# Performance work log

Measured on AMD Instinct MI355X. Metric: run time of the kernel, lower is better.

## Reference

```python
"""Hybrid bidirectional encoder block (one macaron layer + final RMSNorm).

Per layer (pre-RMSNorm everywhere, plain residual adds):
  x = x + 1/2 * SwiGLU_1(RMSNorm(x))
  h = RMSNorm(x); p = h @ W_in  (single combined projection, columns partitioned)
      MLA head group    : q-latent | kv-latent | shared decoupled rotary key
      dilated head group: q | k | v
  x = x + W_out( concat[ RMSNorm_g(MLA(p)), RMSNorm_g(DilatedSWA(p)) ] )
  x = x + 1/2 * SwiGLU_2(RMSNorm(x))
y = RMSNorm(x)

Input  x: (BATCH, SEQ, D_MODEL) float32.  Output: (BATCH, SEQ, D_MODEL).
All per-layer parameters carry a leading DEPTH axis.
"""
import jax, jax.numpy as jnp
from jax import lax
import numpy as np

D_MODEL = 1024
BATCH = 32
SEQ = 2048
DEPTH = 1

D_MIX = D_MODEL
HEAD_DIM = 64
N_MLA_HEADS = D_MIX // 2 // HEAD_DIM
N_DIL_HEADS = D_MIX // 2 // HEAD_DIM
MLA_NOPE_DIM = HEAD_DIM
MLA_ROPE_DIM = HEAD_DIM // 2
MLA_V_DIM = HEAD_DIM
MLA_Q_LORA = 3 * D_MODEL // 8
MLA_KV_LORA = D_MODEL // 4
D_MLA_OUT = N_MLA_HEADS * MLA_V_DIM
D_DIL_OUT = N_DIL_HEADS * HEAD_DIM
D_IN_PROJ = MLA_Q_LORA + MLA_KV_LORA + MLA_ROPE_DIM + 3 * D_DIL_OUT
IN_SPLITS = (MLA_Q_LORA, MLA_Q_LORA + MLA_KV_LORA, MLA_Q_LORA + MLA_KV_LORA + MLA_ROPE_DIM)
DIL_PAIRS = ((128, 1), (512, 4), (2048, 16))
PARTIAL_ROT_DIM = HEAD_DIM // 4
ROPE_THETA = 500000.0
D_FF = ((8 * D_MODEL // 3 + 255) // 256) * 256
Q_BLOCK = 128
NORM_EPS = 1e-6
MASK_VALUE = -1e30


def rms_norm(x, g):
    xf = x.astype(jnp.float32)
    y = xf * lax.rsqrt(jnp.mean(xf * xf, axis=-1, keepdims=True) + NORM_EPS)
    return (y * g.astype(jnp.float32)).astype(x.dtype)


def swiglu(x, w_gate, w_up, w_down):
    return (jax.nn.silu(x @ w_gate) * (x @ w_up)) @ w_down


def rope_tables(seq, rot_dim, dtype):
    half = rot_dim // 2
    inv_freq = ROPE_THETA ** (-jnp.arange(half, dtype=jnp.float32) * (2.0 / rot_dim))
    ang = jnp.arange(seq, dtype=jnp.float32)[:, None] * inv_freq[None, :]
    return jnp.cos(ang).astype(dtype), jnp.sin(ang).astype(dtype)


def apply_rope(x, cos, sin):
    half = cos.shape[-1]
    c = cos[:, None, :]
    s = sin[:, None, :]
    x1 = x[..., :half]
    x2 = x[..., half:2 * half]
    return jnp.concatenate([x1 * c - x2 * s, x2 * c + x1 * s, x[..., 2 * half:]], axis=-1)


def dense_attention(q, k, v):
    b, s, h, dk = q.shape
    nb = s // Q_BLOCK
    scale = dk ** -0.5
    qb = q.reshape(b, nb, Q_BLOCK, h, dk).transpose(1, 0, 2, 3, 4)

    def one_block(qblk):
        sc = jnp.einsum('bqhd,bkhd->bhqk', qblk, k, preferred_element_type=jnp.float32) * scale
        p = jax.nn.softmax(sc, axis=-1)
        return jnp.einsum('bhqk,bkhd->bqhd', p.astype(v.dtype), v)

    out = lax.map(one_block, qb)
    return out.transpose(1, 0, 2, 3, 4).reshape(b, s, h, v.shape[-1])


def banded_attention(q, k, v, half):
    L, dh = q.shape[-2], q.shape[-1]
    lead = q.shape[:-2]
    blk = min(Q_BLOCK, L)
    nb = -(-L // blk)
    lp = nb * blk
    span = blk + 2 * half
    pad_lead = [(0, 0)] * len(lead)
    qp = jnp.pad(q, pad_lead + [(0, lp - L), (0, 0)])
    kp = jnp.pad(k, pad_lead + [(half, lp - L + half), (0, 0)])
    vp = jnp.pad(v, pad_lead + [(half, lp - L + half), (0, 0)])
    idx = np.arange(nb)[:, None] * blk + np.arange(span)[None, :]
    kb = jnp.take(kp, idx, axis=-2)
    vb = jnp.take(vp, idx, axis=-2)
    qb = qp.reshape(*lead, nb, blk, dh)
    sc = jnp.einsum('...nqd,...nkd->...nqk', qb, kb, preferred_element_type=jnp.float32) * (dh ** -0.5)
    key_pos = idx - half
    t = np.arange(span)[None, :]
    qi = np.arange(blk)[:, None]
    band = (t >= qi) & (t <= qi + 2 * half)
    valid = (key_pos >= 0) & (key_pos < L)
    mask = band[None, :, :] & valid[:, None, :]
    sc = jnp.where(mask, sc, MASK_VALUE)
    m = jnp.max(sc, axis=-1, keepdims=True)
    p = jnp.exp(sc - m)
    denom = jnp.sum(p, axis=-1, keepdims=True)
    o = jnp.einsum('...nqk,...nkd->...nqd', (p / denom).astype(v.dtype), vb)
    lse = (m + jnp.log(denom))[..., 0]
    o = o.reshape(*lead, lp, dh)[..., :L, :]
    lse = lse.reshape(*lead, lp)[..., :L]
    return o, lse


def dilated_attention(q, k, v):
    b, s, h, dh = q.shape
    outs, lses = [], []
    for window, dil in DIL_PAIRS:
        L = s // dil

        def strided(t):
            return t.reshape(b, L, dil, h, dh).transpose(0, 2, 3, 1, 4)

        o, lse = banded_attention(strided(q), strided(k), strided(v), window // (2 * dil))
        outs.append(o.transpose(0, 3, 1, 2, 4).reshape(b, s, h, dh))
        lses.append(lse.transpose(0, 3, 1, 2).reshape(b, s, h))
    w = jax.nn.softmax(jnp.stack(lses, axis=0), axis=0)
    return jnp.einsum('nbsh,nbshd->bshd', w.astype(q.dtype), jnp.stack(outs, axis=0))


def _dense(key, fan_in, fan_out):
    return jax.random.normal(key, (DEPTH, fan_in, fan_out), jnp.float32) * fan_in ** -0.5


def _gain(key, dim):
    return 1.0 + 0.02 * jax.random.normal(key, (DEPTH, dim), jnp.float32)


def setup_inputs(seed: int = 0) -> dict:
    key = jax.random.key(seed)
    ks = jax.random.split(key, 20)
    return {
        "x": jax.random.normal(ks[0], (BATCH, SEQ, D_MODEL), jnp.float32),
        "ffn1_norm": _gain(ks[1], D_MODEL),
        "ffn1_w_gate": _dense(ks[2], D_MODEL, D_FF),
        "ffn1_w_up": _dense(ks[3], D_MODEL, D_FF),
        "ffn1_w_down": _dense(ks[4], D_FF, D_MODEL),
        "mix_norm": _gain(ks[5], D_MODEL),
        "w_in": _dense(ks[6], D_MODEL, D_IN_PROJ),
        "mla_q_norm": _gain(ks[7], MLA_Q_LORA),
        "mla_w_uq": _dense(ks[8], MLA_Q_LORA, N_MLA_HEADS * (MLA_NOPE_DIM + MLA_ROPE_DIM)),
        "mla_kv_norm": _gain(ks[9], MLA_KV_LORA),
        "mla_w_ukv": _dense(ks[10], MLA_KV_LORA, N_MLA_HEADS * (MLA_NOPE_DIM + MLA_V_DIM)),
        "mla_out_norm": _gain(ks[11], D_MLA_OUT),
        "dil_out_norm": _gain(ks[12], D_DIL_OUT),
        "w_out": _dense(ks[13], D_MIX, D_MODEL),
        "ffn2_norm": _gain(ks[14], D_MODEL),
        "ffn2_w_gate": _dense(ks[15], D_MODEL, D_FF),
        "ffn2_w_up": _dense(ks[16], D_MODEL, D_FF),
        "ffn2_w_down": _dense(ks[17], D_FF, D_MODEL),
        "final_norm": 1.0 + 0.02 * jax.random.normal(ks[18], (D_MODEL,), jnp.float32),
    }


def reference(x, ffn1_norm, ffn1_w_gate, ffn1_w_up, ffn1_w_down, mix_norm, w_in,
              mla_q_norm, mla_w_uq, mla_kv_norm, mla_w_ukv, mla_out_norm, dil_out_norm,
              w_out, ffn2_norm, ffn2_w_gate, ffn2_w_up, ffn2_w_down, final_norm):
    b, s, _ = x.shape
    cos_p, sin_p = rope_tables(s, PARTIAL_ROT_DIM, x.dtype)
    cos_m, sin_m = rope_tables(s, MLA_ROPE_DIM, x.dtype)
    for l in range(DEPTH):
        x = x + 0.5 * swiglu(rms_norm(x, ffn1_norm[l]), ffn1_w_gate[l], ffn1_w_up[l], ffn1_w_down[l])

        h = rms_norm(x, mix_norm[l])
        proj = h @ w_in[l]
        c_q, c_kv, k_rope, qkv_dil = jnp.split(proj, IN_SPLITS, axis=-1)

        q = (rms_norm(c_q, mla_q_norm[l]) @ mla_w_uq[l]).reshape(b, s, N_MLA_HEADS, MLA_NOPE_DIM + MLA_ROPE_DIM)
        q_mla = jnp.concatenate([q[..., :MLA_NOPE_DIM], apply_rope(q[..., MLA_NOPE_DIM:], cos_m, sin_m)], axis=-1)
        kv = (rms_norm(c_kv, mla_kv_norm[l]) @ mla_w_ukv[l]).reshape(b, s, N_MLA_HEADS, MLA_NOPE_DIM + MLA_V_DIM)
        k_nope = kv[..., :MLA_NOPE_DIM]
        v_mla = kv[..., MLA_NOPE_DIM:]
        k_r = apply_rope(k_rope[:, :, None, :], cos_m, sin_m)
        k_mla = jnp.concatenate([k_nope, jnp.broadcast_to(k_r, (b, s, N_MLA_HEADS, MLA_ROPE_DIM))], axis=-1)
        o_mla = dense_attention(q_mla, k_mla, v_mla).reshape(b, s, D_MLA_OUT)

        qkv = qkv_dil.reshape(b, s, 3, N_DIL_HEADS, HEAD_DIM)
        q_d = apply_rope(qkv[:, :, 0], cos_p, sin_p)
        k_d = apply_rope(qkv[:, :, 1], cos_p, sin_p)
        v_d = qkv[:, :, 2]
        o_dil = dilated_attention(q_d, k_d, v_d).reshape(b, s, D_DIL_OUT)

        mixed = jnp.concatenate([rms_norm(o_mla, mla_out_norm[l]), rms_norm(o_dil, dil_out_norm[l])], axis=-1)
        x = x + mixed @ w_out[l]

        x = x + 0.5 * swiglu(rms_norm(x, ffn2_norm[l]), ffn2_w_gate[l], ffn2_w_up[l], ffn2_w_down[l])
    return rms_norm(x, final_norm)
```

## Files before the change

kernel.hip:

```cpp
#include <hip/hip_runtime.h>
#include <hip/hip_cooperative_groups.h>
#include <cmath>
#include <cstdio>
#include <cstdint>
namespace pg8 {
#define PG8_LAS __attribute__((address_space(3)))
typedef unsigned short bf16_t;
typedef short bf16x8 __attribute__((ext_vector_type(8)));
typedef float f32x4 __attribute__((ext_vector_type(4)));
typedef unsigned u32x4 __attribute__((ext_vector_type(4)));
constexpr int BM = 256, BK = 64, HALF = 128, HTB = HALF * BK * 2  , STAGE_BYTES = 8 * HTB, NXCD = 8, WGM = 8;

__host__ __device__ __forceinline__ int lds_byte(int r, int c) { const int st = (r >> 4) * 2 + (c >> 5), rr = r & 15, cc = c & 31, ob = rr * 64 + cc * 2; return st * 1024 + (ob ^ (((ob >> 9) & 1) << 5)); }
__host__ __device__ __forceinline__ void stage_rc(int b, int& R, int& C) { const int st = b / 1024, sb = b % 1024, swz = sb ^ (((sb >> 9) & 1) << 5); R = (st >> 1) * 16 + swz / 64; C = (st & 1) * 32 + (swz % 64) / 2; }
__host__ __device__ __forceinline__ int perm32(int rho) { const int n = rho >> 4, i = rho & 15; return 8 * (i >> 2) + 4 * n + (i & 3); }

struct Unit { int pm, pn; };
struct Gemm { const bf16_t* A; const bf16_t* Bt; int M, N, K; };

struct StaticOrder {
    int nM, nN, nwg, G, c;
    __host__ __device__ void init(int M, int N, int G_, int c_) { nM = M / BM; nN = N / BM; nwg = nM * nN; G = G_; c = c_; }
    __host__ __device__ bool next(int i, Unit& u) const {
        const long L = (long)i * G + c; if (L >= nwg) return false;
// ... 117 lines not shown
    if constexpr (Epi::AFTER_DRAIN) { E.fused(acc, cur, wr, wc, fr, fq, lds, wid, lane); S.done(cur); }
#undef PG8_SA
#undef PG8_SB
#undef PG8_STAGE
#undef PG8_LDA
#undef PG8_LDB
#undef PG8_MMA
#undef PG8_WAIT_V
#undef PG8_WAIT_L
#undef PG8_BAR
#undef PG8_SCHED
}
}

namespace cg = cooperative_groups;

#define LAS __attribute__((address_space(3)))
typedef unsigned short bf16_t;
typedef float f32x4 __attribute__((ext_vector_type(4)));
typedef float f32x16 __attribute__((ext_vector_type(16)));
typedef short bf16x8 __attribute__((ext_vector_type(8)));
typedef short s16x4 __attribute__((ext_vector_type(4)));
typedef unsigned u32x2 __attribute__((ext_vector_type(2)));
typedef unsigned u32x4 __attribute__((ext_vector_type(4)));
using pg8::Unit;
typedef float f32x2_t __attribute__((ext_vector_type(2))); typedef __bf16 bf16x2_t __attribute__((ext_vector_type(2)));
__device__ __forceinline__ unsigned cvt_pk_bf16(float lo, float hi) { const f32x2_t v = {lo, hi}; const bf16x2_t b = __builtin_convertvector(v, bf16x2_t); return __builtin_bit_cast(unsigned, b); }

constexpr int NT = 65536, SEQ = 2048, DM = 1024, FF = 2816, NWAVES = 8;
constexpr float EPS = 1e-6f, LOG2E = 1.4426950408889634f;
constexpr float QSCALE_D = 0.125f * LOG2E;
constexpr float QSCALE_M = 0.10206207261596577f * LOG2E;

constexpr size_t MiB = 1u << 20;
constexpr size_t WS_W1GU = 0, WS_W1D = 11 * MiB, WS_W2GU = 17 * MiB, WS_W2D = 28 * MiB, WS_WIN = 34 * MiB, WS_WUQ = 39 * MiB, WS_WUKV = 40 * MiB, WS_WOUT = 41 * MiB;
constexpr size_t WS_ROPE = 43 * MiB;
constexpr size_t WS_SS0 = 44 * MiB, WS_SS1 = 48 * MiB, WS_SS2 = 52 * MiB, WS_SS3 = 56 * MiB, WS_SSQ = 60 * MiB, WS_SSKV = 62 * MiB;
constexpr size_t WS_BAR = 63 * MiB;
constexpr size_t WS_XB = 64 * MiB;
constexpr size_t WS_KVM = WS_XB;
constexpr size_t WS_H = 192 * MiB;
constexpr size_t WS_OD0 = 192 * MiB, WS_OD1 = 256 * MiB, WS_OD2 = 320 * MiB, WS_OMIX = 384 * MiB, WS_LSE = 512 * MiB;
constexpr size_t WS_QD = 544 * MiB, WS_KD = 608 * MiB, WS_VD = 672 * MiB, WS_CQ = 736 * MiB, WS_CKV = 784 * MiB, WS_KR = 816 * MiB, WS_QM = 820 * MiB, WS_END = 916 * MiB;

__device__ __forceinline__ float fast_exp2(float x) { return __builtin_amdgcn_exp2f(x); }
__device__ __forceinline__ float fast_rcp(float x) { return __builtin_amdgcn_rcpf(x); }
__device__ __forceinline__ float bf2f(unsigned short b) { return __uint_as_float((unsigned)b << 16); }
__device__ __forceinline__ float sum4(f32x4 a) { return (a[0] + a[1]) + (a[2] + a[3]); }
__device__ __forceinline__ float sq4(f32x4 a) { return (a[0] * a[0] + a[1] * a[1]) + (a[2] * a[2] + a[3] * a[3]); }
__device__ __forceinline__ float rstd_parts16(const float* ss, int row, float invn) {
    const f32x4* p = (const f32x4*)(ss + (size_t)row * 16);
    const float s = (sum4(p[0]) + sum4(p[1])) + (sum4(p[2]) + sum4(p[3]));
    return rsqrtf(s * invn + EPS);
}

#define EPI_RELANE() int fr, fq; { int t_ = threadIdx.x; asm volatile("" : "+v"(t_)); fr = t_ & 15; fq = (t_ >> 4) & 3; }
struct EpiGateUp {
    static constexpr bool PERM = true, AFTER_DRAIN = false;
    bf16_t* H; const float* ss;
    __device__ __forceinline__ void operator()(const f32x4 (&acc)[2][2][4][2], const Unit& u, int wr, int wc, int fr_in, int fq_in) const {
        EPI_RELANE();
        const int row0 = u.pm * 256 + wr * 64 + fr, col = u.pn * 128 + wc * 32 + 8 * fq;
#pragma unroll
        for (int ai = 0; ai < 2; ++ai)
#pragma unroll
            for (int m = 0; m < 4; ++m) {
                const int row = row0 + ai * 128 + m * 16;
                const float rs = rstd_parts16(ss, row, 1.0f / 1024.0f);
                float o[8];
#pragma unroll
                for (int n = 0; n < 2; ++n)
#pragma unroll
                    for (int j = 0; j < 4; ++j) {
                        const float g = acc[ai][0][m][n][j] * rs, up = acc[ai][1][m][n][j] * rs;
                        o[4 * n + j] = g * fast_rcp(1.0f + fast_exp2(-g * LOG2E)) * up;
                    }
                u32x4 w; w.x = cvt_pk_bf16(o[0], o[1]); w.y = cvt_pk_bf16(o[2], o[3]); w.z = cvt_pk_bf16(o[4], o[5]); w.w = cvt_pk_bf16(o[6], o[7]);
                *(u32x4*)(H + (size_t)row * FF + col) = w;
            }
    }
};
struct EpiResid {
    static constexpr bool PERM = false, AFTER_DRAIN = false;
    const float* base; float* out; bf16_t* xb; float* ss; float alpha;
    __device__ __forceinline__ void operator()(const f32x4 (&acc)[2][2][4][2], const Unit& u, int wr, int wc, int fr_in, int fq_in) const {
        EPI_RELANE();
        const int row0 = u.pm * 256 + wr * 64 + fr, col0 = u.pn * 256 + wc * 32 + 4 * fq;
#pragma unroll
        for (int ai = 0; ai < 2; ++ai)
#pragma unroll
            for (int m = 0; m < 4; ++m) {
                const int row = row0 + ai * 128 + m * 16; float sq = 0.f;
#pragma unroll
                for (int bj = 0; bj < 2; ++bj)
#pragma unroll
                    for (int n = 0; n < 2; ++n) {
                        const size_t off = (size_t)row * DM + col0 + bj * 128 + n * 16;
                        const f32x4 b = *(const f32x4*)(base + off);
                        const f32x4 v = b + acc[ai][bj][m][n] * alpha;
                        *(f32x4*)(out + off) = v; sq += sq4(v);
                        if (xb) { u32x2 w; w.x = cvt_pk_bf16(v[0], v[1]); w.y = cvt_pk_bf16(v[2], v[3]); *(u32x2*)(xb + off) = w; }
                    }
                sq += __shfl_xor(sq, 16); sq += __shfl_xor(sq, 32);
                if (fq == 0) ss[(size_t)row * 16 + u.pn * 4 + wc] = sq;
            }
    }
};
struct EpiInProj {
    static constexpr bool PERM = false, AFTER_DRAIN = false;
    const float* ss1; bf16_t *QD, *KD, *VD, *CQ, *CKV, *KR; float *SSQ, *SSKV; const float *cosm, *sinm, *cosp, *sinp;
    __device__ __forceinline__ void operator()(const f32x4 (&acc)[2][2][4][2], const Unit& u, int wr, int wc, int fr_in, int fq_in) const {
        EPI_RELANE();
        const int row0 = u.pm * 256 + wr * 64 + fr, pn = u.pn;
#pragma unroll
        for (int ai = 0; ai < 2; ++ai)
#pragma unroll
            for (int m = 0; m < 4; ++m) {
                const int row = row0 + ai * 128 + m * 16, pos = row & (SEQ - 1);
                const float rs = rstd_parts16(ss1, row, 1.0f / 1024.0f);
                if (pn < 6) {
                    bf16_t* dst = QD + (size_t)(pn >> 1) * ((size_t)NT * 512) + (size_t)row * 512 + (pn & 1) * 256 + wc * 32 + 4 * fq;
                    const float sc = pn < 2 ? rs * QSCALE_D : rs;
                    const bool rope = (pn < 4) && ((wc & 1) == 0);
#pragma unroll
                    for (int bj = 0; bj < 2; ++bj)
#pragma unroll
                        for (int n = 0; n < 2; ++n) {
                            f32x4 v = acc[ai][bj][m][n] * sc;
                            if (n == 0 && rope) {
                                f32x4 pv; pv[0] = __shfl_xor(v[0], 32); pv[1] = __shfl_xor(v[1], 32); pv[2] = __shfl_xor(v[2], 32); pv[3] = __shfl_xor(v[3], 32);
                                const f32x4 c = *(const f32x4*)(cosp + pos * 8 + 4 * (fq & 1)), s = *(const f32x4*)(sinp + pos * 8 + 4 * (fq & 1));
                                v = (fq < 2) ? (v * c - pv * s) : (v * c + pv * s);
                            }
                            u32x2 w; w.x = cvt_pk_bf16(v[0], v[1]); w.y = cvt_pk_bf16(v[2], v[3]);
                            *(u32x2*)(dst + bj * 128 + n * 16) = w;
                        }
                } else if (pn == 6 || pn == 8) {
                    bf16_t* dst = CQ + (pn == 6 ? (size_t)row * 384 : (size_t)NT * 384 + (size_t)row * 256) + wc * 32 + 4 * fq; float sq = 0.f;
#pragma unroll
                    for (int bj = 0; bj < 2; ++bj)
#pragma unroll
                        for (int n = 0; n < 2; ++n) {
                            const f32x4 v = acc[ai][bj][m][n] * rs; sq += sq4(v);
                            u32x2 w; w.x = cvt_pk_bf16(v[0], v[1]); w.y = cvt_pk_bf16(v[2], v[3]);
                            *(u32x2*)(dst + bj * 128 + n * 16) = w;
                        }
                    sq += __shfl_xor(sq, 16); sq += __shfl_xor(sq, 32);
                    if (fq == 0) SSQ[(pn == 6 ? (size_t)row * 8 : (size_t)NT * 8 + (size_t)row * 4) + wc] = sq;
                } else {
                    bf16_t* dst = CQ + (size_t)row * 384 + 256 + wc * 32 + 4 * fq; float sq = 0.f;
#pragma unroll
                    for (int n = 0; n < 2; ++n) {
                        const f32x4 v = acc[ai][0][m][n] * rs; sq += sq4(v);
                        u32x2 w; w.x = cvt_pk_bf16(v[0], v[1]); w.y = cvt_pk_bf16(v[2], v[3]);
                        *(u32x2*)(dst + n * 16) = w;
                    }
                    sq += __shfl_xor(sq, 16); sq += __shfl_xor(sq, 32);
                    if (fq == 0) SSQ[(size_t)row * 8 + 4 + wc] = sq;
                    if (wc == 0) {
                        const f32x4 x1 = acc[ai][1][m][0] * rs, x2 = acc[ai][1][m][1] * rs;
                        const f32x4 c = *(const f32x4*)(cosm + pos * 16 + 4 * fq), s = *(const f32x4*)(sinm + pos * 16 + 4 * fq);
                        const f32x4 o1 = x1 * c - x2 * s, o2 = x2 * c + x1 * s;
                        u32x2 w1, w2; w1.x = cvt_pk_bf16(o1[0], o1[1]); w1.y = cvt_pk_bf16(o1[2], o1[3]); w2.x = cvt_pk_bf16(o2[0], o2[1]); w2.y = cvt_pk_bf16(o2[2], o2[3]);
                        *(u32x2*)(KR + (size_t)row * 32 + 4 * fq) = w1; *(u32x2*)(KR + (size_t)row * 32 + 16 + 4 * fq) = w2;
                    }
                }
            }
    }
};
struct EpiQ {
    static constexpr bool PERM = false, AFTER_DRAIN = false;
    const float* ssq; bf16_t* QM; const float *cosm, *sinm;
    __device__ __forceinline__ void operator()(const f32x4 (&acc)[2][2][4][2], const Unit& u, int wr, int wc, int fr_in, int fq_in) const {
        EPI_RELANE();
        const int row0 = u.pm * 256 + wr * 64 + fr;
#pragma unroll
        for (int ai = 0; ai < 2; ++ai)
#pragma unroll
            for (int m = 0; m < 4; ++m) {
                const int row = row0 + ai * 128 + m * 16, pos = row & (SEQ - 1);
                const f32x4* p = (const f32x4*)(ssq + (size_t)row * 8);
                const float rs = rsqrtf((sum4(p[0]) + sum4(p[1])) * (1.0f / 384.0f) + EPS) * QSCALE_M;
#pragma unroll
                for (int bj = 0; bj < 2; ++bj) {
                    const int g32 = 8 * u.pn + 4 * bj + wc;
                    bf16_t* dst = QM + (size_t)row * 768 + 32 * g32 + 4 * fq;
                    f32x4 v0 = acc[ai][bj][m][0] * rs, v1 = acc[ai][bj][m][1] * rs;
// ... 508 lines not shown
#define XB_TOPGEN   3392
#define XCD_BAR_WORDS 3456
#define XB_SPIN_CAP (1u << 18)

__device__ __forceinline__ unsigned xb_ld(unsigned* p)              { return __hip_atomic_load(p, __ATOMIC_RELAXED, __HIP_MEMORY_SCOPE_AGENT); }
__device__ __forceinline__ unsigned xb_add(unsigned* p, unsigned v) { return __hip_atomic_fetch_add(p, v, __ATOMIC_RELAXED, __HIP_MEMORY_SCOPE_AGENT); }
__device__ __forceinline__ unsigned xb_xcc_id() { return (unsigned)__builtin_amdgcn_s_getreg((3 << 11) | 20) & 0xFu; }
#define XB_SPIN(cond, bar) do { unsigned _sp = 0; while (cond) { __builtin_amdgcn_s_sleep(1); \
    if ((++_sp & 255u) == 0u) { if (xb_ld(&(bar)[XB_TMO])) break; if (_sp > XB_SPIN_CAP) { atomicAdd(&(bar)[XB_TMO], 1u); break; } } } } while (0)

struct XcdBarrier {
    unsigned* bar; unsigned x;
    volatile LAS unsigned* st;
};

__device__ __forceinline__ XcdBarrier xcd_barrier_post(unsigned* bar, volatile LAS unsigned* st) {
    XcdBarrier b; b.bar = bar; b.x = xb_xcc_id(); b.st = st;
    if (threadIdx.x == 0) (void)xb_add(&bar[XB_XCNT(b.x)], 1u);
    return b;
}
__device__ __forceinline__ void xcd_barrier_complete(unsigned* bar, unsigned x, unsigned& nloc, unsigned& nx) {
    const unsigned G = gridDim.x * gridDim.y * gridDim.z;
    unsigned sum, cnt, mine, sp = 0u;
    for (;;) {
        sum = 0u; cnt = 0u; mine = 0u;
#pragma unroll
        for (unsigned j = 0; j < 16; ++j) { const unsigned c = xb_ld(&bar[XB_XCNT(j)]); sum += c; cnt += (c > 0u) ? 1u : 0u; mine = (j == x) ? c : mine; }
        if (sum == G) break;
        __builtin_amdgcn_s_sleep(1);
        if ((++sp & 255u) == 0u) { if (xb_ld(&bar[XB_TMO])) break; if (sp > XB_SPIN_CAP) { atomicAdd(&bar[XB_TMO], 1u); break; } }
    }
    nloc = mine > 0u ? mine : 1u; nx = cnt > 0u ? cnt : 1u;
}

__device__ __forceinline__ void xcd_barrier(const XcdBarrier& b) {
    asm volatile("s_waitcnt vmcnt(0)" ::: "memory");
    __syncthreads();
    if (threadIdx.x == 0) {
        unsigned* bar = b.bar;
        __builtin_amdgcn_s_waitcnt(0);
        unsigned nloc = b.st[0], nx = b.st[1];
        if (nloc == 0u) { xcd_barrier_complete(bar, b.x, nloc, nx); b.st[0] = nloc; b.st[1] = nx; }
        const unsigned old = xb_add(&bar[XB_XSUB(b.x)], 1u);
        const unsigned gen = old / nloc;
        if (old + 1u == (gen + 1u) * nloc) {
            __builtin_amdgcn_fence(__ATOMIC_RELEASE, "agent");
            asm volatile("s_waitcnt vmcnt(0)" ::: "memory");
            const unsigned og = xb_add(&bar[XB_TOP], 1u);
            const unsigned tg = og / nx;
            if (og + 1u == (tg + 1u) * nx) xb_add(&bar[XB_TOPGEN], 1u);
            else XB_SPIN(xb_ld(&bar[XB_TOPGEN]) == tg, bar);
            __builtin_amdgcn_fence(__ATOMIC_ACQUIRE, "agent");
            xb_add(&bar[XB_XGEN(b.x)], 1u);
            asm volatile("s_waitcnt vmcnt(0)" ::: "memory");
        } else {
            XB_SPIN(xb_ld(&bar[XB_XGEN(b.x)]) == gen, bar);
            __builtin_amdgcn_fence(__ATOMIC_ACQUIRE, "agent");
            asm volatile("s_waitcnt vmcnt(0)" ::: "memory");
        }
    }
    __syncthreads();
}

struct Args {
    const float* in[19]; float* out; unsigned char* ws;
};

__global__ void __launch_bounds__(NWAVES * 64) mk_fwd(Args a) {
    extern __shared__ __attribute__((aligned(16))) unsigned char lds_raw[];
    LAS unsigned char* lds = (LAS unsigned char*)lds_raw;
    cg::grid_group grid = cg::this_grid();
    const int tid = threadIdx.x, lane = tid & 63, wave = __builtin_amdgcn_readfirstlane(tid >> 6);
    const int G = gridDim.x, bx = blockIdx.x;
    const int gw = bx * NWAVES + wave, NGW = G * NWAVES;
    unsigned char* ws = a.ws;
    const float* x = a.in[0];
    const float *g_ffn1 = a.in[1], *w1g = a.in[2], *w1u = a.in[3], *w1d = a.in[4], *g_mix = a.in[5], *w_in = a.in[6], *g_q = a.in[7], *w_uq = a.in[8], *g_kv = a.in[9], *w_ukv = a.in[10],
                *g_mo = a.in[11], *g_do = a.in[12], *w_out = a.in[13], *g_ffn2 = a.in[14], *w2g = a.in[15], *w2u = a.in[16], *w2d = a.in[17], *g_fin = a.in[18];
    float* X = a.out;
    bf16_t *W1GU = (bf16_t*)(ws + WS_W1GU), *W1D = (bf16_t*)(ws + WS_W1D), *W2GU = (bf16_t*)(ws + WS_W2GU), *W2D = (bf16_t*)(ws + WS_W2D), *WIN = (bf16_t*)(ws + WS_WIN),
           *WUQ = (bf16_t*)(ws + WS_WUQ), *WUKV = (bf16_t*)(ws + WS_WUKV), *WOUT = (bf16_t*)(ws + WS_WOUT);
    float *COSM = (float*)(ws + WS_ROPE), *SINM = COSM + 2048 * 16, *COSP = SINM + 2048 * 16, *SINP = COSP + 2048 * 8;
    float *SS0 = (float*)(ws + WS_SS0), *SS1 = (float*)(ws + WS_SS1), *SS2 = (float*)(ws + WS_SS2), *SS3 = (float*)(ws + WS_SS3), *SSQ = (float*)(ws + WS_SSQ), *SSKV = (float*)(ws + WS_SSKV);
    bf16_t *XB = (bf16_t*)(ws + WS_XB), *KVM = (bf16_t*)(ws + WS_KVM), *HB = (bf16_t*)(ws + WS_H), *OD = (bf16_t*)(ws + WS_OD0), *OMIX = (bf16_t*)(ws + WS_OMIX);
    float* LSE = (float*)(ws + WS_LSE);
    bf16_t *QD = (bf16_t*)(ws + WS_QD), *KD = (bf16_t*)(ws + WS_KD), *VD = (bf16_t*)(ws + WS_VD), *CQ = (bf16_t*)(ws + WS_CQ), *CKV = (bf16_t*)(ws + WS_CKV), *KR = (bf16_t*)(ws + WS_KR), *QM = (bf16_t*)(ws + WS_QM);

    volatile LAS unsigned* xb_st = (volatile LAS unsigned*)(lds + DIL_LDS);
    if (tid < 2) xb_st[tid] = 0u;
    unsigned* xb_words = (unsigned*)(ws + WS_BAR);
    if (bx == 0) for (int i = tid; i < XCD_BAR_WORDS; i += NWAVES * 64) xb_words[i] = 0u;
    {
        LAS float* scr = (LAS float*)(lds + wave * 16384);
        constexpr int I_GU = 16 * 88, I_D = 44 * 32, I_IN = 16 * 69, I_UQ = 6 * 24, I_UKV = 4 * 32, I_OUT = 16 * 32;
        constexpr int NITEMS = 2 * (2 * I_GU + I_D) + I_IN + I_UQ + I_UKV + I_OUT;
        for (int it = gw; it < NITEMS; it += NGW) {
            int r = it;
            if (r < 2 * (2 * I_GU + I_D)) {
                const int f = r / (2 * I_GU + I_D); r -= f * (2 * I_GU + I_D);
                const float* gg = f ? g_ffn2 : g_ffn1; const float* wg = f ? w2g : w1g; const float* wu = f ? w2u : w1u; const float* wd = f ? w2d : w1d;
                bf16_t* GU = f ? W2GU : W1GU; bf16_t* DD = f ? W2D : W1D;
                if (r < 2 * I_GU) { const int s = r >= I_GU; const int q = s ? r - I_GU : r; const int kb_ = q / 88, nb = q % 88, n0 = 32 * nb;
                    tr_block(s ? wu : wg, 1024, FF, gg, GU, 64 * kb_, n0, 256 * (n0 >> 7) + 128 * s + (n0 & 127), scr, lane); }
                else { r -= 2 * I_GU; const int kb_ = r / 32, nb = r % 32; tr_block(wd, FF, 1024, nullptr, DD, 64 * kb_, 32 * nb, 32 * nb, scr, lane); }
                continue;
            }
            r -= 2 * (2 * I_GU + I_D);
            if (r < I_IN) { const int kb_ = r / 69, nb = r % 69, n0 = 32 * nb;
                int dst;
                if (n0 < 384) dst = 1536 + n0; else if (n0 < 640) dst = 2048 + (n0 - 384); else if (n0 < 672) dst = 1920 + (n0 - 640);
                else if (n0 < 1184) dst = n0 - 672; else if (n0 < 1696) dst = 512 + (n0 - 1184); else dst = 1024 + (n0 - 1696);
                tr_block(w_in, 1024, 2208, g_mix, WIN, 64 * kb_, n0, dst, scr, lane); continue; }
            r -= I_IN;
            if (r < I_UQ) { const int kb_ = r / 24, nb = r % 24; tr_block(w_uq, 384, 768, g_q, WUQ, 64 * kb_, 32 * nb, 32 * nb, scr, lane); continue; }
            r -= I_UQ;
            if (r < I_UKV) { const int kb_ = r / 32, nb = r % 32; tr_block(w_ukv, 256, 1024, g_kv, WUKV, 64 * kb_, 32 * nb, 32 * nb, scr, lane); continue; }
            r -= I_UKV;
            { const int kb_ = r / 32, nb = r % 32, k0 = 64 * kb_; tr_block(w_out, 1024, 1024, k0 < 512 ? g_mo : g_do - 512, WOUT, k0, 32 * nb, 32 * nb, scr, lane); }
        }
        for (int i = bx * 512 + tid; i < 96 * 1024 / 8; i += G * 512) *(u32x4*)(WIN + (size_t)1952 * 1024 + (size_t)i * 8) = (u32x4){0u, 0u, 0u, 0u};
        for (int i = bx * 512 + tid; i < 2048 * 24; i += G * 512) {
            int pos, fi; float invf; float *cdst, *sdst;
            if (i < 2048 * 16) { pos = i >> 4; fi = i & 15; invf = exp2f(-(float)fi * (1.0f / 16.0f) * 18.931568569324174f); cdst = COSM + i; sdst = SINM + i; }
            else { const int k = i - 2048 * 16; pos = k >> 3; fi = k & 7; invf = exp2f(-(float)fi * (1.0f / 8.0f) * 18.931568569324174f); cdst = COSP + k; sdst = SINP + k; }
            const float ang = (float)pos * invf;
            const double rev = (double)ang * 0.15915494309189535; const float fr_ = (float)(rev - floor(rev));
            *cdst = __builtin_amdgcn_cosf(fr_); *sdst = __builtin_amdgcn_sinf(fr_);
        }
        for (int row = gw; row < NT; row += NGW) {
            const f32x4* xr = (const f32x4*)(x + (size_t)row * DM) + lane; float s = 0.f;
            unsigned long long* o8 = (unsigned long long*)(XB + (size_t)row * DM) + lane;
#pragma unroll
            for (int j = 0; j < 4; ++j) { const f32x4 v = xr[64 * j]; s += sq4(v); o8[64 * j] = (unsigned long long)cvt_pk_bf16(v[0], v[1]) | ((unsigned long long)cvt_pk_bf16(v[2], v[3]) << 32); }
            s = wave_sum(s);
            if (lane < 16) SS0[(size_t)row * 16 + lane] = lane == 0 ? s : 0.f;
        }
    }
    grid.sync();
    const XcdBarrier xb = xcd_barrier_post(xb_words, xb_st);
    {
        pg8::Gemm g{XB, W1GU, NT, 2 * FF, DM}; pg8::StaticOrder S; S.init(NT, 2 * FF, G, bx);
        EpiGateUp E{HB, SS0};
        pg8::gemm_phase<EpiGateUp, pg8::StaticOrder, true, true>(lds, g, S, E);
    }
    xcd_barrier(xb);
    {
        pg8::Gemm g{HB, W1D, NT, DM, FF}; pg8::StaticOrder S; S.init(NT, DM, G, bx);
        EpiResid E{x, X, XB, SS1, 0.5f};
        pg8::gemm_phase<EpiResid, pg8::StaticOrder, true, true>(lds, g, S, E);
    }
    xcd_barrier(xb);
    {
        pg8::Gemm g{XB, WIN, NT, 2304, DM}; pg8::StaticOrder S; S.init(NT, 2304, G, bx);
        EpiInProj E{SS1, QD, KD, VD, CQ, CKV, KR, SSQ, SSKV, COSM, SINM, COSP, SINP};
        pg8::gemm_phase<EpiInProj, pg8::StaticOrder, true, true>(lds, g, S, E);
    }
    xcd_barrier(xb);
    {
        { pg8::Gemm g{CQ, WUQ, NT, 768, 384}; pg8::StaticOrder S; S.init(NT, 768, G, bx); EpiQ E{SSQ, QM, COSM, SINM};
          pg8::gemm_phase<EpiQ, pg8::StaticOrder, true, true>(lds, g, S, E); }
        { pg8::Gemm g{CKV, WUKV, NT, 1024, 256}; pg8::StaticOrder S; S.init(NT, 1024, G, bx); EpiKV E{SSKV, KVM};
          pg8::gemm_phase<EpiKV, pg8::StaticOrder, true, true>(lds, g, S, E); }
        __syncthreads();
        AttnIO io{QM, KVM, KR, OMIX, QD, KD, VD, OD, LSE};
        dil_phase(lds, io, bx, G);
    }
    xcd_barrier(xb);
    {
        AttnIO io{QM, KVM, KR, OMIX, QD, KD, VD, OD, LSE};
        for (int u = bx; u < 256 * 8; u += G) attn_unit<false>(lds, io, u);
    }
    xcd_barrier(xb);
    for (int row = gw; row < NT; row += NGW) {
        {
            u32x4* p = (u32x4*)(OMIX + (size_t)row * 1024 + lane * 8); const u32x4 w = *p; float v[8];
#pragma unroll
            for (int e = 0; e < 4; ++e) { v[2 * e] = __uint_as_float(w[e] << 16); v[2 * e + 1] = __uint_as_float(w[e] & 0xffff0000u); }
            float s = 0.f;
#pragma unroll
            for (int e = 0; e < 8; ++e) s += v[e] * v[e];
            const float rs = rsqrtf(wave_sum(s) * (1.0f / 512.0f) + EPS);
            u32x4 o; o.x = cvt_pk_bf16(v[0] * rs, v[1] * rs); o.y = cvt_pk_bf16(v[2] * rs, v[3] * rs); o.z = cvt_pk_bf16(v[4] * rs, v[5] * rs); o.w = cvt_pk_bf16(v[6] * rs, v[7] * rs);
            *p = o;
        }
        {
            const int hd = lane >> 3;
            const float l0 = LSE[((size_t)0 * NT + row) * 8 + hd], l1 = LSE[((size_t)1 * NT + row) * 8 + hd], l2 = LSE[((size_t)2 * NT + row) * 8 + hd];
            const float mx = fmaxf(l0, fmaxf(l1, l2));
            float w0 = fast_exp2(l0 - mx), w1 = fast_exp2(l1 - mx), w2 = fast_exp2(l2 - mx);
            const float inv = 1.0f / (w0 + w1 + w2); w0 *= inv; w1 *= inv; w2 *= inv;
            float v[8];
#pragma unroll
            for (int e = 0; e < 8; ++e) v[e] = 0.f;
#pragma unroll
            for (int n = 0; n < 3; ++n) {
                const u32x4 w = *(const u32x4*)(OD + (size_t)n * NT * 512 + (size_t)row * 512 + lane * 8); const float wn = n == 0 ? w0 : (n == 1 ? w1 : w2);
#pragma unroll
                for (int e = 0; e < 4; ++e) { v[2 * e] += wn * __uint_as_float(w[e] << 16); v[2 * e + 1] += wn * __uint_as_float(w[e] & 0xffff0000u); }
            }
            float s = 0.f;
#pragma unroll
            for (int e = 0; e < 8; ++e) s += v[e] * v[e];
            const float rs = rsqrtf(wave_sum(s) * (1.0f / 512.0f) + EPS);
            u32x4 o; o.x = cvt_pk_bf16(v[0] * rs, v[1] * rs); o.y = cvt_pk_bf16(v[2] * rs, v[3] * rs); o.z = cvt_pk_bf16(v[4] * rs, v[5] * rs); o.w = cvt_pk_bf16(v[6] * rs, v[7] * rs);
            *(u32x4*)(OMIX + (size_t)row * 1024 + 512 + lane * 8) = o;
        }
    }
    xcd_barrier(xb);
    {
        pg8::Gemm g{OMIX, WOUT, NT, DM, DM}; pg8::StaticOrder S; S.init(NT, DM, G, bx);
        EpiResid E{X, X, XB, SS2, 1.0f};
        pg8::gemm_phase<EpiResid, pg8::StaticOrder, true, true>(lds, g, S, E);
    }
    xcd_barrier(xb);
    {
        pg8::Gemm g{XB, W2GU, NT, 2 * FF, DM}; pg8::StaticOrder S; S.init(NT, 2 * FF, G, bx);
        EpiGateUp E{HB, SS2};
        pg8::gemm_phase<EpiGateUp, pg8::StaticOrder, true, true>(lds, g, S, E);
    }
    xcd_barrier(xb);
    {
        pg8::Gemm g{HB, W2D, NT, DM, FF}; pg8::StaticOrder S; S.init(NT, DM, G, bx);
        EpiResid E{X, X, nullptr, SS3, 0.5f};
        pg8::gemm_phase<EpiResid, pg8::StaticOrder, true, true>(lds, g, S, E);
    }
    xcd_barrier(xb);
    for (int row = gw; row < NT; row += NGW) {
        const float rs = rstd_parts16(SS3, row, 1.0f / 1024.0f);
        f32x4* xr = (f32x4*)(X + (size_t)row * DM) + lane; const f32x4* gr = (const f32x4*)g_fin + lane;
#pragma unroll
        for (int j = 0; j < 4; ++j) { const f32x4 v = xr[64 * j] * rs * gr[64 * j]; xr[64 * j] = v; }
    }
}

extern "C" void kernel_launch(void* const* d_in, const int* in_sizes, int n_in, void* d_out, int out_size, void* d_ws, size_t ws_size, hipStream_t stream) {
    constexpr int LDS_BYTES = 147456; static_assert(DIL_LDS + 64 <= LDS_BYTES, "LDS map");
    static int grid = 0;
    if (grid == 0) {
        if (n_in != 19 || in_sizes[0] != NT * DM || out_size != NT * DM || ws_size < WS_END) {
            fprintf(stderr, "kernel_launch: unexpected problem geometry (n_in %d, in0 %d, out %d, ws %zu); nothing launched\n", n_in, n_in > 0 ? in_sizes[0] : -1, out_size, ws_size); grid = -1; return; }
        int dev = 0, cus = 0, per_cu = 0;
        hipGetDevice(&dev); hipDeviceGetAttribute(&cus, hipDeviceAttributeMultiprocessorCount, dev);
        if (hipFuncSetAttribute((const void*)mk_fwd, hipFuncAttributeMaxDynamicSharedMemorySize, LDS_BYTES) != hipSuccess) { fprintf(stderr, "kernel_launch: hipFuncSetAttribute failed\n"); grid = -1; return; }
        if (hipOccupancyMaxActiveBlocksPerMultiprocessor(&per_cu, (const void*)mk_fwd, NWAVES * 64, LDS_BYTES) != hipSuccess || per_cu < 1) { fprintf(stderr, "kernel_launch: occupancy query says %d blocks per CU\n", per_cu); per_cu = 1; }
        (void)hipGetLastError();
        grid = cus;
    }
    if (grid < 0) return;
    Args a{};
    for (int i = 0; i < 19; ++i) a.in[i] = (const float*)d_in[i];
    a.out = (float*)d_out; a.ws = (unsigned char*)d_ws;
    void* args[] = {&a};
    hipError_t e = hipLaunchCooperativeKernel((const void*)mk_fwd, dim3(grid), dim3(NWAVES * 64), args, LDS_BYTES, stream);
    if (e != hipSuccess) fprintf(stderr, "kernel_launch: cooperative launch failed: %s (grid %d)\n", hipGetErrorString(e), grid);
}
```

Measured before the change: 4.017 ms.

## Keep residual stream in bf16 and fuse final RMSNorm into last GEMM epilogue

The residual stream is now held only as bf16 in XB, so the epilogue no longer reads and writes an fp32 copy. The last down-projection epilogue keeps its results in registers, waits on a per-row-panel atomic counter until all four column tiles have written their partial sums of squares, then applies the final RMSNorm and writes fp32 output directly. This removes a grid barrier and a full-tensor pass. The KV buffer is aliased onto the output buffer, and the initial bf16 conversion loop handles four rows per wave. The cost is bf16 rounding of the residual at every step, which risks accuracy, plus a spin-wait that can stall or deadlock if the panel's tiles are not co-resident.

```diff
diff --git a/kernel.hip b/kernel.hip
--- a/kernel.hip
+++ b/kernel.hip
@@ -223,7 +223,7 @@
 };
 struct EpiResid {
     static constexpr bool PERM = false, AFTER_DRAIN = false;
-    const float* base; float* out; bf16_t* xb; float* ss; float alpha;
+    bf16_t* xb; float* ss; float alpha;
     __device__ __forceinline__ void operator()(const f32x4 (&acc)[2][2][4][2], const Unit& u, int wr, int wc, int fr_in, int fq_in) const {
         EPI_RELANE();
         const int row0 = u.pm * 256 + wr * 64 + fr, col0 = u.pn * 256 + wc * 32 + 4 * fq;
@@ -236,14 +236,66 @@
                 for (int bj = 0; bj < 2; ++bj)
 #pragma unroll
                     for (int n = 0; n < 2; ++n) {
-                        const size_t off = (size_t)row * DM + col0 + bj * 128 + n * 16;
-                        const f32x4 b = *(const f32x4*)(base + off);
-                        const f32x4 v = b + acc[ai][bj][m][n] * alpha;
-                        *(f32x4*)(out + off) = v; sq += sq4(v);
-                        if (xb) { u32x2 w; w.x = cvt_pk_bf16(v[0], v[1]); w.y = cvt_pk_bf16(v[2], v[3]); *(u32x2*)(xb + off) = w; }
+                        u32x2* p = (u32x2*)(xb + (size_t)row * DM + col0 + bj * 128 + n * 16);
+                        const u32x2 bw = *p;
+                        const f32x4 b = {__uint_as_float(bw.x << 16), __uint_as_float(bw.x & 0xffff0000u), __uint_as_float(bw.y << 16), __uint_as_float(bw.y & 0xffff0000u)};
+                        const f32x4 v = b + acc[ai][bj][m][n] * alpha; sq += sq4(v);
+                        u32x2 w; w.x = cvt_pk_bf16(v[0], v[1]); w.y = cvt_pk_bf16(v[2], v[3]); *p = w;
                     }
                 sq += __shfl_xor(sq, 16); sq += __shfl_xor(sq, 32);
                 if (fq == 0) ss[(size_t)row * 16 + u.pn * 4 + wc] = sq;
+            }
+    }
+};
+struct EpiFinal {
+    static constexpr bool PERM = false, AFTER_DRAIN = false;
+    const bf16_t* xb; float* X; float* ss; unsigned* cnt; const float* gfin; LAS float* tab;
+    __device__ __forceinline__ void operator()(f32x4 (&acc)[2][2][4][2], const Unit& u, int wr, int wc, int fr_in, int fq_in) const {
+        EPI_RELANE();
+        int tid = threadIdx.x; asm volatile("" : "+v"(tid));
+        const int row0 = u.pm * 256 + wr * 64 + fr, col0 = u.pn * 256 + wc * 32 + 4 * fq;
+#pragma unroll
+        for (int ai = 0; ai < 2; ++ai)
+#pragma unroll
+            for (int m = 0; m < 4; ++m) {
+                const int row = row0 + ai * 128 + m * 16; float sq = 0.f;
+#pragma unroll
+                for (int bj = 0; bj < 2; ++bj)
+#pragma unroll
+                    for (int n = 0; n < 2; ++n) {
+                        const u32x2 bw = *(const u32x2*)(xb + (size_t)row * DM + col0 + bj * 128 + n * 16);
+                        const f32x4 b = {__uint_as_float(bw.x << 16), __uint_as_float(bw.x & 0xffff0000u), __uint_as_float(bw.y << 16), __uint_as_float(bw.y & 0xffff0000u)};
+                        const f32x4 v = b + acc[ai][bj][m][n] * 0.5f; acc[ai][bj][m][n] = v; sq += sq4(v);
+                    }
+                sq += __shfl_xor(sq, 16); sq += __shfl_xor(sq, 32);
+                if (fq == 0) ss[(size_t)row * 16 + u.pn * 4 + wc] = sq;
+            }
+        asm volatile("s_waitcnt vmcnt(0)" ::: "memory");
+        __syncthreads();
+        if (tid == 0) {
+            unsigned* c = cnt + 64 * u.pm;
+            __builtin_amdgcn_fence(__ATOMIC_RELEASE, "agent"); asm volatile("s_waitcnt vmcnt(0)" ::: "memory");
+            __hip_atomic_fetch_add(c, 1u, __ATOMIC_RELAXED, __HIP_MEMORY_SCOPE_AGENT);
+            unsigned sp = 0;
+            while (__hip_atomic_load(c, __ATOMIC_RELAXED, __HIP_MEMORY_SCOPE_AGENT) < 4u) { __builtin_amdgcn_s_sleep(2); if (++sp > (1u << 22)) break; }
+            __builtin_amdgcn_fence(__ATOMIC_ACQUIRE, "agent"); asm volatile("s_waitcnt vmcnt(0)" ::: "memory");
+        }
+        __syncthreads();
+        if (tid < 256) tab[tid] = rstd_parts16(ss, u.pm * 256 + tid, 1.0f / 1024.0f);
+        __syncthreads();
+#pragma unroll
+        for (int ai = 0; ai < 2; ++ai)
+#pragma unroll
+            for (int m = 0; m < 4; ++m) {
+                const int r = ai * 128 + wr * 64 + m * 16 + fr; const float rs = tab[r];
+#pragma unroll
+                for (int bj = 0; bj < 2; ++bj)
+#pragma unroll
+                    for (int n = 0; n < 2; ++n) {
+                        const int col = col0 + bj * 128 + n * 16;
+                        const f32x4 g = *(const f32x4*)(gfin + col);
+                        *(f32x4*)(X + (size_t)(u.pm * 256 + r) * DM + col) = acc[ai][bj][m][n] * rs * g;
+                    }
             }
     }
 };
@@ -918,14 +970,15 @@
            *WUQ = (bf16_t*)(ws + WS_WUQ), *WUKV = (bf16_t*)(ws + WS_WUKV), *WOUT = (bf16_t*)(ws + WS_WOUT);
     float *COSM = (float*)(ws + WS_ROPE), *SINM = COSM + 2048 * 16, *COSP = SINM + 2048 * 16, *SINP = COSP + 2048 * 8;
     float *SS0 = (float*)(ws + WS_SS0), *SS1 = (float*)(ws + WS_SS1), *SS2 = (float*)(ws + WS_SS2), *SS3 = (float*)(ws + WS_SS3), *SSQ = (float*)(ws + WS_SSQ), *SSKV = (float*)(ws + WS_SSKV);
-    bf16_t *XB = (bf16_t*)(ws + WS_XB), *KVM = (bf16_t*)(ws + WS_KVM), *HB = (bf16_t*)(ws + WS_H), *OD = (bf16_t*)(ws + WS_OD0), *OMIX = (bf16_t*)(ws + WS_OMIX);
+    bf16_t *XB = (bf16_t*)(ws + WS_XB), *KVM = (bf16_t*)a.out, *HB = (bf16_t*)(ws + WS_H), *OD = (bf16_t*)(ws + WS_OD0), *OMIX = (bf16_t*)(ws + WS_OMIX);
     float* LSE = (float*)(ws + WS_LSE);
     bf16_t *QD = (bf16_t*)(ws + WS_QD), *KD = (bf16_t*)(ws + WS_KD), *VD = (bf16_t*)(ws + WS_VD), *CQ = (bf16_t*)(ws + WS_CQ), *CKV = (bf16_t*)(ws + WS_CKV), *KR = (bf16_t*)(ws + WS_KR), *QM = (bf16_t*)(ws + WS_QM);
 
     volatile LAS unsigned* xb_st = (volatile LAS unsigned*)(lds + DIL_LDS);
     if (tid < 2) xb_st[tid] = 0u;
     unsigned* xb_words = (unsigned*)(ws + WS_BAR);
-    if (bx == 0) for (int i = tid; i < XCD_BAR_WORDS; i += NWAVES * 64) xb_words[i] = 0u;
+    unsigned* pan_cnt = xb_words + 4096;
+    if (bx == 0) for (int i = tid; i < 4096 + 256 * 64; i += NWAVES * 64) xb_words[i] = 0u;
     {
         LAS float* scr = (LAS float*)(lds + wave * 16384);
         constexpr int I_GU = 16 * 88, I_D = 44 * 32, I_IN = 16 * 69, I_UQ = 6 * 24, I_UKV = 4 * 32, I_OUT = 16 * 32;
@@ -963,13 +1016,20 @@
             const double rev = (double)ang * 0.15915494309189535; const float fr_ = (float)(rev - floor(rev));
             *cdst = __builtin_amdgcn_cosf(fr_); *sdst = __builtin_amdgcn_sinf(fr_);
         }
-        for (int row = gw; row < NT; row += NGW) {
-            const f32x4* xr = (const f32x4*)(x + (size_t)row * DM) + lane; float s = 0.f;
-            unsigned long long* o8 = (unsigned long long*)(XB + (size_t)row * DM) + lane;
-#pragma unroll
-            for (int j = 0; j < 4; ++j) { const f32x4 v = xr[64 * j]; s += sq4(v); o8[64 * j] = (unsigned long long)cvt_pk_bf16(v[0], v[1]) | ((unsigned long long)cvt_pk_bf16(v[2], v[3]) << 32); }
-            s = wave_sum(s);
-            if (lane < 16) SS0[(size_t)row * 16 + lane] = lane == 0 ? s : 0.f;
+        for (int row0 = gw * 4; row0 < NT; row0 += NGW * 4) {
+            f32x4 v[4][4];
+#pragma unroll
+            for (int q = 0; q < 4; ++q) { const f32x4* xr = (const f32x4*)(x + (size_t)(row0 + q) * DM) + lane;
+#pragma unroll
+                for (int j = 0; j < 4; ++j) v[q][j] = xr[64 * j]; }
+#pragma unroll
+            for (int q = 0; q < 4; ++q) {
+                float sacc = 0.f; unsigned long long* o8 = (unsigned long long*)(XB + (size_t)(row0 + q) * DM) + lane;
+#pragma unroll
+                for (int j = 0; j < 4; ++j) { sacc += sq4(v[q][j]); o8[64 * j] = (unsigned long long)cvt_pk_bf16(v[q][j][0], v[q][j][1]) | ((unsigned long long)cvt_pk_bf16(v[q][j][2], v[q][j][3]) << 32); }
+                sacc = wave_sum(sacc);
+                if (lane < 16) SS0[(size_t)(row0 + q) * 16 + lane] = lane == 0 ? sacc : 0.f;
+            }
         }
     }
     grid.sync();
@@ -982,7 +1042,7 @@
     xcd_barrier(xb);
     {
         pg8::Gemm g{HB, W1D, NT, DM, FF}; pg8::StaticOrder S; S.init(NT, DM, G, bx);
-        EpiResid E{x, X, XB, SS1, 0.5f};
+        EpiResid E{XB, SS1, 0.5f};
         pg8::gemm_phase<EpiResid, pg8::StaticOrder, true, true>(lds, g, S, E);
     }
     xcd_barrier(xb);
@@ -1045,7 +1105,7 @@
     xcd_barrier(xb);
     {
         pg8::Gemm g{OMIX, WOUT, NT, DM, DM}; pg8::StaticOrder S; S.init(NT, DM, G, bx);
-        EpiResid E{X, X, XB, SS2, 1.0f};
+        EpiResid E{XB, SS2, 1.0f};
         pg8::gemm_phase<EpiResid, pg8::StaticOrder, true, true>(lds, g, S, E);
     }
     xcd_barrier(xb);
@@ -1057,15 +1117,8 @@
     xcd_barrier(xb);
     {
         pg8::Gemm g{HB, W2D, NT, DM, FF}; pg8::StaticOrder S; S.init(NT, DM, G, bx);
-        EpiResid E{X, X, nullptr, SS3, 0.5f};
-        pg8::gemm_phase<EpiResid, pg8::StaticOrder, true, true>(lds, g, S, E);
-    }
-    xcd_barrier(xb);
-    for (int row = gw; row < NT; row += NGW) {
-        const float rs = rstd_parts16(SS3, row, 1.0f / 1024.0f);
-        f32x4* xr = (f32x4*)(X + (size_t)row * DM) + lane; const f32x4* gr = (const f32x4*)g_fin + lane;
-#pragma unroll
-        for (int j = 0; j < 4; ++j) { const f32x4 v = xr[64 * j] * rs * gr[64 * j]; xr[64 * j] = v; }
+        EpiFinal E{XB, X, SS3, pan_cnt, g_fin, (LAS float*)(lds + 131072)};
+        pg8::gemm_phase<EpiFinal, pg8::StaticOrder, true, true>(lds, g, S, E);
     }
 }
 
```

Result: faster. 3.732 ms (-7.1%).
